# Performance work log

Measured on AMD Instinct MI355X. Metric: run time of the kernel, lower is better.

Reference implementation:

```python
"""Hybrid autoregressive decoder trunk: DEPTH interleaved layers alternating a GLA
(gated linear attention, chunked) token mixer and an HGRN2 (gated linear recurrence with
state expansion) token mixer. Every layer also runs a 4-head cross-attention into 256
memory tokens as a parallel head group of the same sub-layer. Each layer is followed by a
squared-ReLU MLP. Pre-RMSNorm everywhere, plain residual adds, one final RMSNorm.

Inputs:  x   (BATCH, SEQ, D_MODEL) float32
         mem (BATCH, MEM_LEN, D_MODEL) float32
         per-layer parameters (see setup_inputs)
Output:  (BATCH, SEQ, D_MODEL)
"""
import jax, jax.numpy as jnp
from jax import lax
import numpy as np

D_MODEL = 1024
BATCH = 4
SEQ = 8192
DEPTH = 4

MEM_LEN = 256
N_MIXERS = 2
CHUNK = 64
NORM_EPS = 1e-6
GLA_HEADS = 4
GLA_DK = (D_MODEL // 2) // GLA_HEADS
GLA_DV = D_MODEL // GLA_HEADS
GLA_GATE_RANK = 16
GLA_TAU = 16.0
HGRN_EXPAND = 128
HGRN_HEADS = D_MODEL // HGRN_EXPAND
HGRN_DF = HGRN_EXPAND
HGRN_FDIM = HGRN_HEADS * HGRN_DF
HGRN_DI = D_MODEL // HGRN_HEADS
XA_HEADS = 4
XA_DH = 128
XA_DIM = XA_HEADS * XA_DH
MLP_HIDDEN = 4 * D_MODEL
MIX_OUT_DIM = D_MODEL + XA_DIM
GLA_SPLITS = (GLA_HEADS * GLA_DK, GLA_HEADS * GLA_DK, GLA_HEADS * GLA_DV, GLA_GATE_RANK, D_MODEL, XA_DIM)
HGRN_SPLITS = (HGRN_FDIM, HGRN_FDIM, D_MODEL, D_MODEL, XA_DIM)
GLA_IN_DIM = sum(GLA_SPLITS)
HGRN_IN_DIM = sum(HGRN_SPLITS)


def rms_norm(x, gain):
    x32 = x.astype(jnp.float32)
    y = x32 * lax.rsqrt(jnp.mean(x32 * x32, axis=-1, keepdims=True) + NORM_EPS)
    return (y * gain.astype(jnp.float32)).astype(x.dtype)


def split_cols(a, sizes):
    idx = [int(v) for v in np.cumsum(sizes)[:-1]]
    return jnp.split(a, idx, axis=-1)


def chunked_gated_linear_attention(q, k, v, log_decay):
    """Causal recurrence S_t = diag(exp(log_decay_t)) S_{t-1} + k_t^T v_t, o_t = q_t S_t.
    q, k, log_decay: (B, T, H, dk); v: (B, T, H, dv); returns (B, T, H, dv) float32.
    Chunkwise form: intra-chunk exact masked decays, inter-chunk state carried by lax.scan."""
    B, T, H, dk = q.shape
    dv = v.shape[-1]
    n = T // CHUNK

    def to_chunks(a):
        return a.astype(jnp.float32).reshape(B, n, CHUNK, H, a.shape[-1]).transpose(1, 0, 3, 2, 4)

    causal = jnp.tril(jnp.ones((CHUNK, CHUNK), dtype=bool))[None, None, :, :, None]

    def step(S, inp):
        qb, kb, vb, gb = inp
        b = jnp.cumsum(gb, axis=2)
        rel = jnp.exp(jnp.where(causal, b[:, :, :, None, :] - b[:, :, None, :, :], -jnp.inf))
        attn = jnp.einsum('bhtd,bhsd,bhtsd->bhts', qb, kb, rel)
        o = (jnp.einsum('bhtd,bhdv->bhtv', qb * jnp.exp(b), S)
             + jnp.einsum('bhts,bhsv->bhtv', attn, vb))
        b_last = b[:, :, -1, :]
        S = (jnp.exp(b_last)[..., None] * S
             + jnp.einsum('bhsd,bhsv->bhdv', kb * jnp.exp(b_last[:, :, None, :] - b), vb))
        return S, o

    S0 = jnp.zeros((B, H, dk, dv), jnp.float32)
    _, o = lax.scan(step, S0, (to_chunks(q), to_chunks(k), to_chunks(v), to_chunks(log_decay)))
    return o.transpose(1, 0, 3, 2, 4).reshape(B, T, H, dv)


def gla_branch(h, w_in, w_gate2, b_gate, out_gain):
    """GLA token mixer. Returns (mixer values (B,T,D_MODEL), memory queries (B,T,XA_DIM))."""
    B, T, _ = h.shape
    q, k, v, g_lr, r, xq = split_cols(h @ w_in, GLA_SPLITS)
    q = q.reshape(B, T, GLA_HEADS, GLA_DK) * (GLA_DK ** -0.5)
    k = k.reshape(B, T, GLA_HEADS, GLA_DK)
    v = v.reshape(B, T, GLA_HEADS, GLA_DV)
    z = (g_lr @ w_gate2 + b_gate).astype(jnp.float32)
    log_alpha = (jax.nn.log_sigmoid(z) / GLA_TAU).reshape(B, T, GLA_HEADS, GLA_DK)
    o = chunked_gated_linear_attention(q, k, v, log_alpha)
    o = rms_norm(o, out_gain) * jax.nn.silu(r.astype(jnp.float32)).reshape(B, T, GLA_HEADS, GLA_DV)
    return o.reshape(B, T, D_MODEL).astype(h.dtype), xq


def hgrn2_branch(h, w_in, lower_bound, out_gain):
    """HGRN2 token mixer with forget-gate lower bound. Returns (values, memory queries)."""
    B, T, _ = h.shape
    q, f, i, g, xq = split_cols(h @ w_in, HGRN_SPLITS)
    q = jax.nn.silu(q).reshape(B, T, HGRN_HEADS, HGRN_DF) * (HGRN_DF ** -0.5)
    lb = lower_bound.astype(jnp.float32)
    forget = lb + (1.0 - lb) * jax.nn.sigmoid(f.astype(jnp.float32))
    k = (1.0 - forget).reshape(B, T, HGRN_HEADS, HGRN_DF)
    log_f = jnp.log(forget).reshape(B, T, HGRN_HEADS, HGRN_DF)
    i = i.reshape(B, T, HGRN_HEADS, HGRN_DI)
    o = chunked_gated_linear_attention(q, k, i, log_f)
    o = rms_norm(o, out_gain) * jax.nn.silu(g.astype(jnp.float32)).reshape(B, T, HGRN_HEADS, HGRN_DI)
    return o.reshape(B, T, D_MODEL).astype(h.dtype), xq


def memory_cross_attention(xq, m, w_kv):
    """4-head softmax cross-attention from every position into the memory tokens.
    xq: (B,T,XA_DIM); m: normed memory (B,MEM_LEN,D_MODEL). Returns (B,T,XA_DIM)."""
    B, T, _ = xq.shape
    km, vm = split_cols(m @ w_kv, (XA_DIM, XA_DIM))
    qh = xq.reshape(B, T, XA_HEADS, XA_DH)
    km = km.reshape(B, -1, XA_HEADS, XA_DH)
    vm = vm.reshape(B, -1, XA_HEADS, XA_DH)
    scores = jnp.einsum('bthd,bmhd->bhtm', qh, km).astype(jnp.float32) * (XA_DH ** -0.5)
    p = jax.nn.softmax(scores, axis=-1).astype(vm.dtype)
    out = jnp.einsum('bhtm,bmhd->bthd', p, vm)
    return out.reshape(B, T, XA_DIM)


def sq_relu_mlp(h, w_up, w_down):
    u = jax.nn.relu(h @ w_up)
    return (u * u) @ w_down


def setup_inputs(seed: int = 0) -> dict:
    key = jax.random.key(seed)
    ks = jax.random.split(key, 20)
    n_gla = len(range(0, DEPTH, N_MIXERS))
    n_hgrn = len(range(1, DEPTH, N_MIXERS))
    f32 = jnp.float32

    def w(k, shape, fan_in):
        return jax.random.normal(k, shape, f32) * (fan_in ** -0.5)

    def gain(k, shape):
        return 1.0 + 0.02 * jax.random.normal(k, shape, f32)

    return {
        "x": jax.random.normal(ks[0], (BATCH, SEQ, D_MODEL), f32),
        "mem": jax.random.normal(ks[1], (BATCH, MEM_LEN, D_MODEL), f32),
        "norm_mix": gain(ks[2], (DEPTH, D_MODEL)),
        "norm_mem": gain(ks[3], (DEPTH, D_MODEL)),
        "w_kv": w(ks[4], (DEPTH, D_MODEL, 2 * XA_DIM), D_MODEL),
        "w_out": w(ks[5], (DEPTH, MIX_OUT_DIM, D_MODEL), MIX_OUT_DIM),
        "norm_mlp": gain(ks[6], (DEPTH, D_MODEL)),
        "w_up": w(ks[7], (DEPTH, D_MODEL, MLP_HIDDEN), D_MODEL),
        "w_down": w(ks[8], (DEPTH, MLP_HIDDEN, D_MODEL), MLP_HIDDEN),
        "gla_w_in": w(ks[9], (n_gla, D_MODEL, GLA_IN_DIM), D_MODEL),
        "gla_w_gate2": w(ks[10], (n_gla, GLA_GATE_RANK, GLA_HEADS * GLA_DK), GLA_GATE_RANK),
        "gla_b_gate": 0.1 * jax.random.normal(ks[11], (n_gla, GLA_HEADS * GLA_DK), f32),
        "gla_out_gain": gain(ks[12], (n_gla, GLA_DV)),
        "hgrn_w_in": w(ks[13], (n_hgrn, D_MODEL, HGRN_IN_DIM), D_MODEL),
        "hgrn_lower_bounds": 0.1 * jax.random.normal(ks[14], (DEPTH, HGRN_FDIM), f32),
        "hgrn_out_gain": gain(ks[15], (n_hgrn, HGRN_DI)),
        "final_norm": gain(ks[16], (D_MODEL,)),
    }


def reference(x, mem, norm_mix, norm_mem, w_kv, w_out, norm_mlp, w_up, w_down,
              gla_w_in, gla_w_gate2, gla_b_gate, gla_out_gain,
              hgrn_w_in, hgrn_lower_bounds, hgrn_out_gain, final_norm):
    p = jax.nn.softmax(hgrn_lower_bounds.astype(jnp.float32), axis=0)
    lower_bounds = jnp.cumsum(p, axis=0) - p[0]

    for i in range(DEPTH):
        j = i // N_MIXERS
        h = rms_norm(x, norm_mix[i])
        m = rms_norm(mem, norm_mem[i])
        if i % N_MIXERS == 0:
            y_mix, xq = gla_branch(h, gla_w_in[j], gla_w_gate2[j], gla_b_gate[j], gla_out_gain[j])
        else:
            y_mix, xq = hgrn2_branch(h, hgrn_w_in[j], lower_bounds[i], hgrn_out_gain[j])
        y_mem = memory_cross_attention(xq, m, w_kv[i])
        x = x + jnp.concatenate([y_mix, y_mem.astype(y_mix.dtype)], axis=-1) @ w_out[i]
        x = x + sq_relu_mlp(rms_norm(x, norm_mlp[i]), w_up[i], w_down[i])
    return rms_norm(x, final_norm)
```

## Files before the change

### kernel.hip

```cpp
#include <hip/hip_runtime.h>
#include <hip/hip_cooperative_groups.h>
#include <cstdio>
#include <cstdint>
namespace cg = cooperative_groups;

#ifndef ONE_LAUNCH
#define ONE_LAUNCH 1
#endif

namespace pg8 {
#define PG8_LAS __attribute__((address_space(3)))
typedef unsigned short bf16_t;
typedef short bf16x8 __attribute__((ext_vector_type(8)));
typedef float f32x4 __attribute__((ext_vector_type(4)));
typedef unsigned u32x4 __attribute__((ext_vector_type(4)));
typedef unsigned u32x2 __attribute__((ext_vector_type(2)));
constexpr int BM = 256, BK = 64, HALF = 128, HTB = HALF * BK * 2, STAGE_BYTES = 8 * HTB, NXCD = 8, WGM = 8;

__host__ __device__ __forceinline__ int lds_byte(int r, int c) { const int st = (r >> 4) * 2 + (c >> 5), rr = r & 15, cc = c & 31, ob = rr * 64 + cc * 2; return st * 1024 + (ob ^ (((ob >> 9) & 1) << 5)); }
__host__ __device__ __forceinline__ void stage_rc(int b, int& R, int& C) { const int st = b / 1024, sb = b % 1024, swz = sb ^ (((sb >> 9) & 1) << 5); R = (st >> 1) * 16 + swz / 64; C = (st & 1) * 32 + (swz % 64) / 2; }
__host__ __device__ __forceinline__ int perm32(int rho) { const int n = rho >> 4, i = rho & 15; return 8 * (i >> 2) + 4 * n + (i & 3); }

struct Unit { int pm, pn; };
struct Gemm { const bf16_t* A; const bf16_t* Bt; int M, N, K, lda, perm; };

struct StaticOrder {
    int nM, nN, nwg, G, c;
    __host__ __device__ void init(int M, int N, int G_, int c_) { nM = M / BM; nN = N / BM; nwg = nM * nN; G = G_; c = c_; }
    __host__ __device__ bool next(int i, Unit& u) const {
        const long L = (long)i * G + c; if (L >= nwg) return false;
        int wgid = (int)L; { const int q = nwg / NXCD, r = nwg % NXCD, xcd = wgid % NXCD, off = wgid / NXCD; wgid = (xcd < r ? xcd * (q + 1) : r * (q + 1) + (xcd - r) * q) + off; }
        const int nig = WGM * nN, gid = wgid / nig, fm = gid * WGM, gsz = (nM - fm) < WGM ? (nM - fm) : WGM;
        u.pm = fm + ((wgid % nig) % gsz); u.pn = (wgid % nig) / gsz; return true;
    }
    __device__ __forceinline__ void a_ready(const Unit&) const {}
    __device__ __forceinline__ void done(const Unit&) const {}
};

__device__ __forceinline__ float shx(float v, int mask, int lane) { return __int_as_float(__builtin_amdgcn_ds_bpermute((lane ^ mask) << 2, __float_as_int(v))); }
typedef float f32x2_t __attribute__((ext_vector_type(2)));
typedef __bf16 bf16x2_t __attribute__((ext_vector_type(2)));
__device__ __forceinline__ unsigned cvt_pk_native(float lo, float hi) { const f32x2_t f = {lo, hi}; const bf16x2_t b = __builtin_convertvector(f, bf16x2_t); return __builtin_bit_cast(unsigned, b); }
__device__ __forceinline__ unsigned cvt_pk_bf16(float lo, float hi) { unsigned r; asm volatile("v_cvt_pk_bf16_f32 %0, %1, %2" : "=v"(r) : "v"(lo), "v"(hi)); return r; }

__device__ __forceinline__ float fsigmoid(float v) { return __builtin_amdgcn_rcpf(1.0f + __expf(-v)); }
__device__ __forceinline__ float fsilu(float v) { return v * fsigmoid(v); }
__device__ __forceinline__ float row_rstd(const float* ss, int M, int row, int fq, int lane) {
    const float* p = ss + (size_t)(4 * fq) * M + row;
    float s = (p[0] + p[M]) + (p[2 * (size_t)M] + p[3 * (size_t)M]);
    s += shx(s, 16, lane); s += shx(s, 32, lane);
    return rsqrtf(s * (1.0f / 1024.0f) + 1e-6f);
}
template <int MODE> __device__ __forceinline__ float proj_act(float v, float a) {
    if (MODE == 1) return fsilu(v);
    if (MODE == 2) { const float z = v + a; const float ls = fminf(z, 0.f) - __logf(1.0f + __expf(-fabsf(z))); return ls * 0.0625f; }
    if (MODE == 3) { const float sg = fsigmoid(v); return __logf(a + (1.0f - a) * sg); }
    if (MODE == 4) return fsilu(v) * 0.08838834764831845f;
    if (MODE == 5) { const float r = fmaxf(v, 0.f); return r * r; }
// ... 330 lines not shown
            SEG(wi, 3600, D, 512, 512, Win, 512, gmix, 1023, D, 1.f)
            SEG(wi, 3600, D, 1024, 1024, Win, 2560, gmix, 1023, D, 1.f)
            SEG(wi, 3600, D, 2064, 1024, Win, 1536, gmix, 1023, D, 1.f)
            SEG(wi, 3600, D, 3088, 512, Win, 3584, gmix, 1023, D, QS)
            SEG(wo, D, KOUT, 0, 1024, Wout, 0, og, 255, 1024, 1.f)
            SEG(wu, FF, D, 0, 4096, Wup, 0, gmlp, 1023, D, 1.f)
            SEG(wd, D, FF, 0, 1024, Wdn, 0, (const float*)nullptr, 0, 0, 1.f)
            { const int kb = r >> 3, cb = r & 7, k = kb * 64 + lane; const float* g2 = Pp->gla_w_gate2 + (size_t)j * 16 * 512 + cb * 64;
              const f32x4* wr4 = (const f32x4*)(wi + (size_t)k * 3600 + 2048); const f32x4 w0 = wr4[0], w1 = wr4[1], w2 = wr4[2], w3 = wr4[3]; const float gk = gmix[k];
              for (int c = 0; c < 64; ++c) { float s = 0.f;
#pragma unroll
                  for (int q = 0; q < 4; ++q) { s += w0[q] * g2[q * 512 + c]; s += w1[q] * g2[(4 + q) * 512 + c]; s += w2[q] * g2[(8 + q) * 512 + c]; s += w3[q] * g2[(12 + q) * 512 + c]; }
                  Win[(size_t)(1024 + cb * 64 + c) * D + k] = (bf16)f2bf(s * gk); } }
        }
    } else {
        const float* wi = Pp->hgrn_w_in + (size_t)j * D * 4608; const float* og = Pp->hgrn_out_gain + (size_t)j * 128;
        const int total = 16 * (32 + 32 + 32 + 32 + 16) + 24 * 32 + 16 * 128 + 64 * 32;
        for (int it = gw; it < total; it += ngw) { int r = it;
            SEG(wi, 4608, D, 0, 1024, Win, 0, gmix, 1023, D, 1.f)
            SEG(wi, 4608, D, 1024, 1024, Win, 1024, gmix, 1023, D, 1.f)
            SEG(wi, 4608, D, 2048, 1024, Win, 3072, gmix, 1023, D, 1.f)
            SEG(wi, 4608, D, 3072, 1024, Win, 2048, gmix, 1023, D, 1.f)
            SEG(wi, 4608, D, 4096, 512, Win, 4096, gmix, 1023, D, QS)
            SEG(wo, D, KOUT, 0, 1024, Wout, 0, og, 127, 1024, 1.f)
            SEG(wu, FF, D, 0, 4096, Wup, 0, gmlp, 1023, D, 1.f)
            { const int nblk_ = 32; transpose_item(wd, D, FF, 0, Wdn, 0, (const float*)nullptr, 0, 0, 1.f, scr, r, nblk_, lane); }
        }
    }
}
template <class PT> __device__ __forceinline__ void prologue(PT Pp, LAS unsigned char* lds, int gw, int ngw, int wave, int lane) {
    convert_layer(Pp, 0, lds, gw, ngw, wave, lane);
    { LAS float* scr = (LAS float*)(lds + wave * 16384); bf16* Wkv = (bf16*)(Pp->ws + WS_WKV);
      const int per = 16 * 32, total = 4 * per;
      for (int it = gw; it < total; it += ngw) { const int L = it / per, r = it % per;
          transpose_item(Pp->w_kv + (size_t)L * D * 1024, 1024, D, 0, Wkv + (size_t)L * 1024 * D, 0, Pp->norm_mem + (size_t)L * D, 1023, D, 1.f, scr, r, 32, lane); } }
    { float* LB = (float*)(Pp->ws + WS_LB);
      for (int c = gw * 64 + lane; c < 1024; c += ngw * 64) { const float v0 = Pp->hgrn_lb[c], v1 = Pp->hgrn_lb[1024 + c], v2 = Pp->hgrn_lb[2048 + c], v3 = Pp->hgrn_lb[3072 + c];
          const float mx = fmaxf(fmaxf(v0, v1), fmaxf(v2, v3)); const float e0 = expf(v0 - mx), e1 = expf(v1 - mx), e2 = expf(v2 - mx), e3 = expf(v3 - mx); const float inv = 1.0f / (e0 + e1 + e2 + e3);
          LB[c] = 0.f; LB[1024 + c] = e1 * inv; LB[2048 + c] = (e1 + e2) * inv; LB[3072 + c] = (e1 + e2 + e3) * inv; } }
    bf16* XB = (bf16*)(Pp->ws + WS_XB); float* SS = (float*)(Pp->ws + WS_SS); bf16* MB = (bf16*)(Pp->ws + WS_MEMB); float* SSM = (float*)(Pp->ws + WS_SSM);
    for (int m = gw; m < M + MROWS; m += ngw) {
        const bool ism = m >= M; const int row = ism ? m - M : m;
        const f32x4* xr = (const f32x4*)((ism ? Pp->mem : Pp->x) + (size_t)row * D) + lane; unsigned long long* o8 = (unsigned long long*)((ism ? MB : XB) + (size_t)row * D) + lane;
        float s = 0.f;
#pragma unroll
        for (int j = 0; j < 4; ++j) { const f32x4 v = xr[64 * j]; s += (v.x * v.x + v.y * v.y) + (v.z * v.z + v.w * v.w); o8[64 * j] = (unsigned long long)pk2(v.x, v.y) | ((unsigned long long)pk2(v.z, v.w) << 32); }
        s = wave_sum(s, lane);
        if (ism) { if (lane == 0) SSM[row] = s; }
        else if (lane < 16) SS[(size_t)lane * M + row] = lane == 0 ? s : 0.f;
    }
}
constexpr int KT_STR = 144;
constexpr int QS_STR = 272;
constexpr int L_TOT = 0;
constexpr int L_KT = 2048;
constexpr int L_VT = L_KT + 128 * KT_STR;
constexpr int L_QS = L_VT + 256 * KT_STR;
constexpr int L_KS = L_QS + 64 * QS_STR;
constexpr int L_AT = L_KS + 64 * QS_STR;
constexpr int L_RED = L_AT + 64 * KT_STR;
static_assert(L_RED + 2048 <= LDS_BYTES, "mixer LDS map");

template <bool HGRN>
__device__ __forceinline__ void chunk_cumsum(LAS unsigned char* lds, const bf16* base, int ld, int lacol, int kcol, int d, int rg, float (&bb)[16], float (&kv)[16], float& blast) {
#pragma unroll
    for (int i = 0; i < 16; ++i) { const bf16* rp = base + (size_t)(rg * 16 + i) * ld; const float la = bf2f(rp[lacol + d]); bb[i] = la; kv[i] = HGRN ? (1.0f - __expf(la)) : bf2f(rp[kcol + d]); }
#pragma unroll
    for (int i = 1; i < 16; ++i) bb[i] += bb[i - 1];
    LAS float* tot = (LAS float*)(lds + L_TOT);
    tot[rg * 128 + d] = bb[15];
    __syncthreads();
    const float t0 = tot[d], t1 = tot[128 + d], t2 = tot[256 + d], t3 = tot[384 + d];
    const float off = rg == 0 ? 0.f : (rg == 1 ? t0 : (rg == 2 ? t0 + t1 : t0 + t1 + t2));
    blast = (t0 + t1) + (t2 + t3);
#pragma unroll
    for (int i = 0; i < 16; ++i) bb[i] += off;
}
template <int DV>
__device__ __forceinline__ void load_vt(LAS unsigned char* lds, const bf16* base, int ld, int vcol, int tid) {
    constexpr int RPT = DV / 8;
    const int v = tid % DV, part = tid / DV;
    unsigned w[RPT / 2];
#pragma unroll
    for (int i = 0; i < RPT / 2; ++i) { const unsigned lo = base[(size_t)(part * RPT + 2 * i) * ld + vcol + v], hi = base[(size_t)(part * RPT + 2 * i + 1) * ld + vcol + v]; w[i] = lo | (hi << 16); }
    LAS u32x4* dst = (LAS u32x4*)(lds + L_VT + v * KT_STR + part * RPT * 2);
#pragma unroll
    for (int i = 0; i < RPT / 8; ++i) dst[i] = (u32x4){w[4 * i], w[4 * i + 1], w[4 * i + 2], w[4 * i + 3]};
}
template <int DV, bool HGRN>
__device__ __forceinline__ void pass_a(LAS unsigned char* lds, const bf16* proj, bf16* GS, float* DEC, int G, int bid, const int tid) {
    constexpr int H = HGRN ? 8 : 4, LD = HGRN ? HGRN_N : GLA_N, NTW = DV / 128;
    const int lane = tid & 63, wave = tid >> 6, g = lane >> 4, l15 = lane & 15, d = tid & 127, rg = tid >> 7;
    for (int u = bid; u < BATCH * H * NCH; u += G) {
        const int b = u / (H * NCH), h = (u / NCH) % H, n = u % NCH;
        const bf16* base = proj + (size_t)(b * T + n * CH) * LD;
        const int lacol = 1024 + h * 128, kcol = 512 + h * 128, vcol = (HGRN ? 3072 : 2560) + h * DV;
        float bb[16], kv[16], blast;
        chunk_cumsum<HGRN>(lds, base, LD, lacol, kcol, d, rg, bb, kv, blast);
        { unsigned w[8];
#pragma unroll
          for (int i = 0; i < 8; ++i) w[i] = pk2(kv[2 * i] * __expf(-bb[2 * i]), kv[2 * i + 1] * __expf(-bb[2 * i + 1]));
          LAS u32x4* dst = (LAS u32x4*)(lds + L_KT + d * KT_STR + rg * 32);
          dst[0] = (u32x4){w[0], w[1], w[2], w[3]}; dst[1] = (u32x4){w[4], w[5], w[6], w[7]}; }
        if (rg == 0) DEC[(size_t)u * 128 + d] = __expf(blast);
        load_vt<DV>(lds, base, LD, vcol, tid);
        __syncthreads();
        f32x4 acc[8][NTW];
#pragma unroll
        for (int mt = 0; mt < 8; ++mt)
#pragma unroll
            for (int nt = 0; nt < NTW; ++nt) acc[mt][nt] = (f32x4){0.f, 0.f, 0.f, 0.f};
#pragma unroll
        for (int kk = 0; kk < 2; ++kk) {
            bf16x8 bfr[NTW];
#pragma unroll
            for (int nt = 0; nt < NTW; ++nt) bfr[nt] = *(const LAS bf16x8*)(lds + L_VT + ((wave * NTW + nt) * 16 + l15) * KT_STR + (kk * 32 + 8 * g) * 2);
#pragma unroll
            for (int mt = 0; mt < 8; ++mt) { const bf16x8 afr = *(const LAS bf16x8*)(lds + L_KT + (mt * 16 + l15) * KT_STR + (kk * 32 + 8 * g) * 2);
#pragma unroll
                for (int nt = 0; nt < NTW; ++nt) acc[mt][nt] = MFMA16(afr, bfr[nt], acc[mt][nt]); }
        }
#pragma unroll
        for (int mt = 0; mt < 8; ++mt)
#pragma unroll
            for (int nt = 0; nt < NTW; ++nt) asm volatile("s_nop 7\n\ts_nop 7" : "+v"(acc[mt][nt]));
#pragma unroll
        for (int nt = 0; nt < NTW; ++nt) { bf16* gp = GS + ((size_t)u * DV + (wave * NTW + nt) * 16 + l15) * 128 + 4 * g;
#pragma unroll
            for (int mt = 0; mt < 8; ++mt) { u32x2 w; w.x = pk2(acc[mt][nt][0], acc[mt][nt][1]); w.y = pk2(acc[mt][nt][2], acc[mt][nt][3]); *(u32x2*)(gp + mt * 16) = w; } }
        __syncthreads();
    }
}
template <int DV, bool HGRN>
__device__ __forceinline__ void pass_b(bf16* GS, const float* DEC, int G, int bid, const int tid) {
    constexpr int H = HGRN ? 8 : 4, E = DV * 128, E4 = E / 4;
    const int nthreads = G * NT;
    for (int i = bid * NT + tid; i < BATCH * H * E4; i += nthreads) {
        const int bh = i / E4, e = (i % E4) * 4, d = e & 127;
        float S0 = 0.f, S1 = 0.f, S2 = 0.f, S3 = 0.f;
        u32x2* gp = (u32x2*)(GS + (size_t)bh * NCH * E + e); const f32x4* dp = (const f32x4*)(DEC + (size_t)bh * NCH * 128 + d);
        for (int n0 = 0; n0 < NCH; n0 += 8) {
            u32x2 gv[8]; f32x4 dv[8];
#pragma unroll
            for (int q = 0; q < 8; ++q) { gv[q] = gp[(size_t)(n0 + q) * (E / 4)]; dv[q] = dp[(size_t)(n0 + q) * 32]; }
#pragma unroll
            for (int q = 0; q < 8; ++q) {
                u32x2 o; o.x = pk2(S0, S1); o.y = pk2(S2, S3); gp[(size_t)(n0 + q) * (E / 4)] = o;
                S0 = dv[q].x * (S0 + __uint_as_float(gv[q].x << 16)); S1 = dv[q].y * (S1 + __uint_as_float(gv[q].x & 0xffff0000u));
                S2 = dv[q].z * (S2 + __uint_as_float(gv[q].y << 16)); S3 = dv[q].w * (S3 + __uint_as_float(gv[q].y & 0xffff0000u)); }
        }
    }
}
template <int DV, bool HGRN>
__device__ __forceinline__ void pass_c(LAS unsigned char* lds, bf16* proj, const bf16* GS, int G, int bid, const int tid) {
    constexpr int H = HGRN ? 8 : 4, LD = HGRN ? HGRN_N : GLA_N, MTW = DV / 128;
    const int lane = tid & 63, wave = tid >> 6, g = lane >> 4, l15 = lane & 15, d = tid & 127, rg = tid >> 7;
    for (int u = bid; u < BATCH * H * NCH; u += G) {
        const int b = u / (H * NCH), h = (u / NCH) % H, n = u % NCH;
        bf16* base = proj + (size_t)(b * T + n * CH) * LD;
        const int qcol = h * 128, lacol = 1024 + h * 128, kcol = 512 + h * 128, vcol = (HGRN ? 3072 : 2560) + h * DV, gcol = (HGRN ? 2048 : 1536) + h * DV;
        float bb[16], kv[16], blast;
        chunk_cumsum<HGRN>(lds, base, LD, lacol, kcol, d, rg, bb, kv, blast);
#pragma unroll
        for (int i = 0; i < 16; ++i) { const int s = rg * 16 + i; const float q = bf2f(base[(size_t)s * LD + qcol + d]);
            *(LAS bf16*)(lds + L_QS + s * QS_STR + d * 2) = (bf16)f2bf(q * __expf(bb[i]));
            *(LAS bf16*)(lds + L_KS + s * QS_STR + d * 2) = (bf16)f2bf(kv[i] * __expf(-bb[i])); }
        load_vt<DV>(lds, base, LD, vcol, tid);
        __syncthreads();
        { const int tt = wave >> 1;
#pragma unroll
          for (int si = 0; si < 2; ++si) { const int st = (wave & 1) * 2 + si; f32x4 c = (f32x4){0.f, 0.f, 0.f, 0.f};
#pragma unroll
              for (int kk = 0; kk < 4; ++kk) { const bf16x8 afr = *(const LAS bf16x8*)(lds + L_KS + (st * 16 + l15) * QS_STR + (kk * 32 + 8 * g) * 2);
                  const bf16x8 bfr = *(const LAS bf16x8*)(lds + L_QS + (tt * 16 + l15) * QS_STR + (kk * 32 + 8 * g) * 2); c = MFMA16(afr, bfr, c); }
              const int t = tt * 16 + l15, s0 = st * 16 + 4 * g;
              u32x2 w; w.x = pk2(s0 <= t ? c[0] : 0.f, s0 + 1 <= t ? c[1] : 0.f); w.y = pk2(s0 + 2 <= t ? c[2] : 0.f, s0 + 3 <= t ? c[3] : 0.f);
              *(LAS u32x2*)(lds + L_AT + t * KT_STR + s0 * 2) = w; } }
        __syncthreads();
        f32x4 acc[MTW][4];
#pragma unroll
        for (int mt = 0; mt < MTW; ++mt)
#pragma unroll
            for (int nt = 0; nt < 4; ++nt) acc[mt][nt] = (f32x4){0.f, 0.f, 0.f, 0.f};
        const int v0 = wave * MTW * 16;
#pragma unroll
        for (int kk = 0; kk < 4; ++kk) {
            bf16x8 afr[MTW];
#pragma unroll
            for (int mt = 0; mt < MTW; ++mt) afr[mt] = *(const bf16x8*)(GS + ((size_t)u * DV + v0 + mt * 16 + l15) * 128 + kk * 32 + 8 * g);
#pragma unroll
            for (int nt = 0; nt < 4; ++nt) { const bf16x8 bfr = *(const LAS bf16x8*)(lds + L_QS + (nt * 16 + l15) * QS_STR + (kk * 32 + 8 * g) * 2);
#pragma unroll
                for (int mt = 0; mt < MTW; ++mt) acc[mt][nt] = MFMA16(afr[mt], bfr, acc[mt][nt]); }
        }
#pragma unroll
        for (int kk = 0; kk < 2; ++kk) {
            bf16x8 afr[MTW];
#pragma unroll
            for (int mt = 0; mt < MTW; ++mt) afr[mt] = *(const LAS bf16x8*)(lds + L_VT + (v0 + mt * 16 + l15) * KT_STR + (kk * 32 + 8 * g) * 2);
#pragma unroll
            for (int nt = 0; nt < 4; ++nt) { const bf16x8 bfr = *(const LAS bf16x8*)(lds + L_AT + (nt * 16 + l15) * KT_STR + (kk * 32 + 8 * g) * 2);
#pragma unroll
                for (int mt = 0; mt < MTW; ++mt) acc[mt][nt] = MFMA16(afr[mt], bfr, acc[mt][nt]); }
        }
        LAS float* red = (LAS float*)(lds + L_RED);
#pragma unroll
        for (int nt = 0; nt < 4; ++nt) { float p = 0.f;
#pragma unroll
            for (int mt = 0; mt < MTW; ++mt) p += (acc[mt][nt][0] * acc[mt][nt][0] + acc[mt][nt][1] * acc[mt][nt][1]) + (acc[mt][nt][2] * acc[mt][nt][2] + acc[mt][nt][3] * acc[mt][nt][3]);
            p += pg8::shx(p, 16, lane); p += pg8::shx(p, 32, lane);
            if (g == 0) red[wave * 64 + nt * 16 + l15] = p; }
        __syncthreads();
#pragma unroll
        for (int nt = 0; nt < 4; ++nt) { const int t = nt * 16 + l15; float s = 0.f;
#pragma unroll
            for (int w = 0; w < 8; ++w) s += red[w * 64 + t];
            const float rstd = rsqrtf(s * (1.0f / DV) + EPS);
            bf16* rowp = base + (size_t)t * LD;
#pragma unroll
            for (int mt = 0; mt < MTW; ++mt) { const int v = v0 + mt * 16 + 4 * g; const u32x2 gt = *(const u32x2*)(rowp + gcol + v);
                u32x2 w; w.x = pk2(acc[mt][nt][0] * rstd * __uint_as_float(gt.x << 16), acc[mt][nt][1] * rstd * __uint_as_float(gt.x & 0xffff0000u));
                w.y = pk2(acc[mt][nt][2] * rstd * __uint_as_float(gt.y << 16), acc[mt][nt][3] * rstd * __uint_as_float(gt.y & 0xffff0000u));
                *(u32x2*)(rowp + vcol + v) = w; } }
        __syncthreads();
    }
}
constexpr int KL_STR = 272, VL_STR = 528, L_KL = 0, L_VL = 256 * KL_STR;
static_assert(L_VL + 128 * VL_STR <= LDS_BYTES, "xattn LDS map");
__device__ __forceinline__ void xattn(LAS unsigned char* lds, bf16* proj, int LD, int xcol, const bf16* KM, const bf16* VMT, int G, int bid, const int tid) {
    const int lane = tid & 63, wave = tid >> 6, g = lane >> 4, l15 = lane & 15;
    for (int w = bid; w < 256; w += G) {
        const int pair = w >> 4, sub = w & 15, b = pair >> 2, h = pair & 3;
        __syncthreads();
#pragma unroll
        for (int i = 0; i < 8; ++i) { const int c = tid + i * NT, m = c >> 4, part = c & 15;
            *(LAS u32x4*)(lds + L_KL + m * KL_STR + part * 16) = *(const u32x4*)(KM + (size_t)(b * 256 + m) * 512 + h * 128 + part * 8); }
#pragma unroll
        for (int i = 0; i < 8; ++i) { const int c = tid + i * NT, dd = c >> 5, part = c & 31;
            *(LAS u32x4*)(lds + L_VL + dd * VL_STR + part * 16) = *(const u32x4*)(VMT + ((size_t)b * 512 + h * 128 + dd) * 256 + part * 8); }
        __syncthreads();
        for (int tile = 0; tile < 4; ++tile) {
            const int r0 = b * T + (sub * 4 + tile) * 128 + wave * 16;
            bf16* qp = proj + (size_t)(r0 + l15) * LD + xcol + h * 128;
            bf16x8 qf[4];
#pragma unroll
            for (int kk = 0; kk < 4; ++kk) qf[kk] = *(const bf16x8*)(qp + kk * 32 + 8 * g);
            f32x4 sc[16];
#pragma unroll
            for (int mt = 0; mt < 16; ++mt) { f32x4 c = (f32x4){0.f, 0.f, 0.f, 0.f};
#pragma unroll
                for (int kk = 0; kk < 4; ++kk) { const bf16x8 afr = *(const LAS bf16x8*)(lds + L_KL + (mt * 16 + l15) * KL_STR + (kk * 32 + 8 * g) * 2); c = MFMA16(afr, qf[kk], c); }
                sc[mt] = c; }
            float mx = -1e30f;
#pragma unroll
            for (int mt = 0; mt < 16; ++mt) mx = fmaxf(mx, fmaxf(fmaxf(sc[mt][0], sc[mt][1]), fmaxf(sc[mt][2], sc[mt][3])));
            mx = fmaxf(mx, pg8::shx(mx, 16, lane)); mx = fmaxf(mx, pg8::shx(mx, 32, lane));
            float sum = 0.f;
#pragma unroll
            for (int mt = 0; mt < 16; ++mt) {
#pragma unroll
                for (int j = 0; j < 4; ++j) { const float p = __expf(sc[mt][j] - mx); sc[mt][j] = p; sum += p; } }
            sum += pg8::shx(sum, 16, lane); sum += pg8::shx(sum, 32, lane);
            const float inv = 1.0f / sum;
            f32x4 oa[8];
#pragma unroll
            for (int dt = 0; dt < 8; ++dt) oa[dt] = (f32x4){0.f, 0.f, 0.f, 0.f};
#pragma unroll
            for (int kb = 0; kb < 8; ++kb) {
                union { bf16x8 v; unsigned u[4]; } pb;
                pb.u[0] = pk2(sc[2 * kb][0], sc[2 * kb][1]); pb.u[1] = pk2(sc[2 * kb][2], sc[2 * kb][3]); pb.u[2] = pk2(sc[2 * kb + 1][0], sc[2 * kb + 1][1]); pb.u[3] = pk2(sc[2 * kb + 1][2], sc[2 * kb + 1][3]);
#pragma unroll
                for (int dt = 0; dt < 8; ++dt) { union { bf16x8 v; u32x2 h[2]; } pa; const LAS unsigned char* vp = lds + L_VL + (dt * 16 + l15) * VL_STR + (kb * 32 + 4 * g) * 2;
                    pa.h[0] = *(const LAS u32x2*)vp; pa.h[1] = *(const LAS u32x2*)(vp + 32); oa[dt] = MFMA16(pa.v, pb.v, oa[dt]); }
            }
#pragma unroll
            for (int dt = 0; dt < 8; ++dt) { u32x2 o; o.x = pk2(oa[dt][0] * inv, oa[dt][1] * inv); o.y = pk2(oa[dt][2] * inv, oa[dt][3] * inv); *(u32x2*)(qp + dt * 16 + 4 * g) = o; }
        }
    }
    __syncthreads();
}
__device__ __forceinline__ void final_norm(float* out, const float* SS, const float* gain, int gw, int ngw, int lane) {
    f32x4 gv[4];
#pragma unroll
    for (int j = 0; j < 4; ++j) gv[j] = ((const f32x4*)gain)[lane + 64 * j];
    for (int m = gw; m < M; m += ngw) {
        float s = lane < 16 ? SS[(size_t)lane * M + m] : 0.f; s = wave_sum(s, lane);
        const float rstd = rsqrtf(s * (1.0f / D) + EPS);
        f32x4* xr = (f32x4*)(out + (size_t)m * D) + lane;
#pragma unroll
        for (int j = 0; j < 4; ++j) { f32x4 v = xr[64 * j]; v = v * rstd * gv[j]; xr[64 * j] = v; }
    }
}

struct Args { Ptrs P; int ph_lo, ph_hi; };
constexpr int N_PHASES = 2 + 7 * DEPTH;
__global__ void __launch_bounds__(NT, 2) fwd_kernel(Args a) {
    extern __shared__ __attribute__((aligned(16))) unsigned char lds_raw[];
#if ONE_LAUNCH
    cg::grid_group grid = cg::this_grid();
    { volatile LAS unsigned* st = (volatile LAS unsigned*)((LAS unsigned char*)lds_raw + LDS_BARST); int t0_ = threadIdx.x; if (t0_ == 0) { st[0] = 0u; st[1] = 0u; } __syncthreads();
      (void)xcd_barrier_post((unsigned*)(a.P.ws + WS_CTL), st, t0_); }
#define SEAM() do { XcdBarrier xb_; xb_.bar = (unsigned*)(ws + WS_CTL); xb_.x = xb_xcc_id(); xb_.st = (volatile LAS unsigned*)(lds + LDS_BARST); xcd_barrier(xb_, tid); if (ph == 0) grid.sync(); } while (0)
#else
#define SEAM() do {} while (0)
#endif
    const int ph_lo = a.ph_lo, ph_hi = a.ph_hi;
    const int wave0 = __builtin_amdgcn_readfirstlane(threadIdx.x >> 6);
    for (int ph = ph_lo; ph < ph_hi; ++ph) {
        const __attribute__((address_space(4))) Args* ap = (const __attribute__((address_space(4))) Args*)__builtin_amdgcn_kernarg_segment_ptr();
        asm volatile("" : "+s"(ap));
        int zero_ = 0; asm volatile("" : "+v"(zero_));
        int tid = wave0 * 64 + (int)__builtin_amdgcn_mbcnt_hi(~0u, __builtin_amdgcn_mbcnt_lo(~0u, (unsigned)zero_)); asm volatile("" : "+v"(tid));
        LAS unsigned char* lds = (LAS unsigned char*)lds_raw;
        const int lane = tid & 63, wave = __builtin_amdgcn_readfirstlane(tid >> 6);
        int G = gridDim.x, bid = blockIdx.x; asm volatile("" : "+s"(G), "+s"(bid));
        const int gw = bid * NWAVES + wave, ngw = G * NWAVES;
        unsigned char* ws = ap->P.ws;
        float* SS = (float*)(ws + WS_SS); bf16* XB = (bf16*)(ws + WS_XB); bf16* GS = (bf16*)(ws + WS_XB); bf16* PROJ = (bf16*)(ws + WS_PROJ);
        int ngemm = 0;
        int L = 0, sp = 0; bool hg = false;
        if (ph == 0) { prologue(&ap->P, lds, gw, ngw, wave, lane); }
        else if (ph == N_PHASES - 1) { final_norm(ap->P.out, SS, ap->P.final_norm, gw, ngw, lane); }
        else {
            L = (ph - 1) / 7; sp = (ph - 1) % 7; hg = (L & 1);
            const int LD = hg ? HGRN_N : GLA_N;
            if (sp == 0) ngemm = (L == 0) ? 2 : 1;
            else if (sp == 1) {
                float* DEC = (float*)(ws + WS_DEC);
                if (hg) pass_a<128, true>(lds, PROJ, GS, DEC, G, bid, tid); else pass_a<256, false>(lds, PROJ, GS, DEC, G, bid, tid);
                xattn(lds, PROJ, LD, hg ? 4096 : 3584, (const bf16*)(ws + WS_KM) + (size_t)L * 1024 * 512, (const bf16*)(ws + WS_VMT) + (size_t)L * 4 * 512 * 256, G, bid, tid);
                if (L + 1 < DEPTH) { convert_layer(&ap->P, L + 1, lds, gw, ngw, wave, lane); }
            } else if (sp == 2) {
                const float* DEC = (const float*)(ws + WS_DEC);
                if (hg) pass_b<128, true>(GS, DEC, G, bid, tid); else pass_b<256, false>(GS, DEC, G, bid, tid);
            } else if (sp == 3) {
                if (hg) pass_c<128, true>(lds, PROJ, GS, G, bid, tid); else pass_c<256, false>(lds, PROJ, GS, G, bid, tid);
            } else ngemm = 1;
        }
        for (int rep = 0; rep < ngemm; ++rep) {
            unsigned char* wb = ws + WS_WT + (size_t)(L & 1) * WT_BUF;
            const int LD = hg ? HGRN_N : GLA_N;
            pg8::Gemm g; pg8::EpiAll E; E.hgrn = hg ? 1 : 0; E.M = M; E.aux = nullptr; E.xin = nullptr; E.xout = nullptr;
            if (sp == 0 && ngemm == 2 && rep == 0) {
                g.A = (const bf16*)(ws + WS_MEMB); g.Bt = (const bf16*)(ws + WS_WKV); g.M = MROWS; g.N = 4096; g.K = D; g.lda = D; g.perm = 0;
                E.kind = 3; E.ldc = 0; E.O = (bf16*)(ws + WS_KM); E.ss = (const float*)(ws + WS_SSM); E.xout = (float*)(ws + WS_VMT);
            } else if (sp == 0) {
                g.A = XB; g.Bt = (const bf16*)(wb + WT_IN); g.M = M; g.N = LD; g.K = D; g.lda = D; g.perm = 1;
                E.kind = 0; E.ldc = LD; E.O = PROJ; E.ss = SS; E.aux = hg ? (const float*)(ws + WS_LB) + (size_t)L * 1024 : ap->P.gla_b_gate + (size_t)(L >> 1) * 512;
            } else if (sp == 4) {
                g.A = PROJ + (hg ? 3072 : 2560); g.Bt = (const bf16*)(wb + WT_OUT); g.M = M; g.N = D; g.K = KOUT; g.lda = LD; g.perm = 0;
                E.kind = 2; E.ldc = D; E.O = XB; E.ss = SS; E.xin = (L == 0) ? ap->P.x : ap->P.out; E.xout = ap->P.out;
            } else if (sp == 5) {
                g.A = XB; g.Bt = (const bf16*)(wb + WT_UP); g.M = M; g.N = FF; g.K = D; g.lda = D; g.perm = 1;
                E.kind = 1; E.ldc = FF; E.O = PROJ; E.ss = SS;
            } else {
                g.A = PROJ; g.Bt = (const bf16*)(wb + WT_DOWN); g.M = M; g.N = D; g.K = FF; g.lda = FF; g.perm = 0;
                E.kind = 2; E.ldc = D; E.O = XB; E.ss = SS; E.xin = ap->P.out; E.xout = ap->P.out;
            }
            pg8::StaticOrder S; S.init(g.M, g.N, G, bid);
            pg8::gemm_phase<pg8::EpiAll, pg8::StaticOrder, true, true>(lds, g, S, E, tid);
        }
        if (ph + 1 < ph_hi) { SEAM(); }
    }
}

extern "C" void kernel_launch(void* const* d_in, const int* in_sizes, int n_in, void* d_out, int out_size, void* d_ws, size_t ws_size, hipStream_t stream) {
    static int grid = 0;
    if (grid == 0) {
        if (n_in != 17 || out_size != M * D || ws_size < WS_END) { fprintf(stderr, "kernel_launch: unexpected shapes (n_in %d out %d ws %zu)\n", n_in, out_size, ws_size); grid = -1; return; }
        int dev = 0, cus = 0, per_cu = 0;
        hipGetDevice(&dev); hipDeviceGetAttribute(&cus, hipDeviceAttributeMultiprocessorCount, dev);
        if (hipFuncSetAttribute((const void*)fwd_kernel, hipFuncAttributeMaxDynamicSharedMemorySize, LDS_BYTES) != hipSuccess) { fprintf(stderr, "kernel_launch: hipFuncSetAttribute failed\n"); grid = -1; return; }
        if (hipOccupancyMaxActiveBlocksPerMultiprocessor(&per_cu, (const void*)fwd_kernel, NT, LDS_BYTES) != hipSuccess || per_cu < 1) { fprintf(stderr, "kernel_launch: occupancy query says %d\n", per_cu); per_cu = 1; }
        (void)hipGetLastError();
        grid = cus * per_cu;
        if (grid > 256) grid = 256;
        grid = (grid / 16) * 16;
        fprintf(stderr, "kernel_launch: grid %d (cus %d per_cu %d)\n", grid, cus, per_cu);
    }
    if (grid <= 0) return;
#if ONE_LAUNCH
    if (hipMemsetAsync((char*)d_ws + WS_CTL, 0, CTL_BYTES, stream) != hipSuccess) { fprintf(stderr, "kernel_launch: memset failed\n"); return; }
#endif
    Args a{};
    const float** pp = (const float**)&a.P;
    for (int i = 0; i < 17; ++i) pp[i] = (const float*)d_in[i];
    a.P.out = (float*)d_out; a.P.ws = (unsigned char*)d_ws;
#if ONE_LAUNCH
    a.ph_lo = 0; a.ph_hi = N_PHASES;
    void* args[] = {&a};
    hipError_t e = hipLaunchCooperativeKernel((const void*)fwd_kernel, dim3(grid), dim3(NT), args, LDS_BYTES, stream);
    if (e != hipSuccess) fprintf(stderr, "kernel_launch: cooperative launch failed: %s (grid %d)\n", hipGetErrorString(e), grid);
#else
    for (int ph = 0; ph < N_PHASES; ++ph) { a.ph_lo = ph; a.ph_hi = ph + 1; hipLaunchKernelGGL(fwd_kernel, dim3(grid), dim3(NT), LDS_BYTES, stream, a); }
#endif
}
// ... 1 lines not shown
```

Before: 6.123 ms.

## Prefetch next chunk's inputs into registers and stage via LDS in mixer passes

Result: faster. 5.595 ms (-8.6%).

```diff
diff --git a/kernel.hip b/kernel.hip
--- a/kernel.hip
+++ b/kernel.hip
@@ -4,6 +4,9 @@
 #include <cstdint>
 namespace cg = cooperative_groups;
 
+#ifndef EXP
+#define EXP 0
+#endif
 #ifndef ONE_LAUNCH
 #define ONE_LAUNCH 1
 #endif
@@ -440,58 +443,91 @@
 }
 constexpr int KT_STR = 144;
 constexpr int QS_STR = 272;
+constexpr int VS_STR = 528;
 constexpr int L_TOT = 0;
-constexpr int L_KT = 2048;
-constexpr int L_VT = L_KT + 128 * KT_STR;
-constexpr int L_QS = L_VT + 256 * KT_STR;
+constexpr int L_LA = 2048;
+constexpr int L_QS = L_LA + 64 * QS_STR;
 constexpr int L_KS = L_QS + 64 * QS_STR;
-constexpr int L_AT = L_KS + 64 * QS_STR;
-constexpr int L_RED = L_AT + 64 * KT_STR;
-static_assert(L_RED + 2048 <= LDS_BYTES, "mixer LDS map");
-
-template <bool HGRN>
-__device__ __forceinline__ void chunk_cumsum(LAS unsigned char* lds, const bf16* base, int ld, int lacol, int kcol, int d, int rg, float (&bb)[16], float (&kv)[16], float& blast) {
-#pragma unroll
-    for (int i = 0; i < 16; ++i) { const bf16* rp = base + (size_t)(rg * 16 + i) * ld; const float la = bf2f(rp[lacol + d]); bb[i] = la; kv[i] = HGRN ? (1.0f - __expf(la)) : bf2f(rp[kcol + d]); }
+constexpr int L_VS = L_KS + 64 * QS_STR;
+constexpr int L_VT = L_VS + 64 * VS_STR;
+constexpr int L_KT = L_VT + 256 * KT_STR;
+constexpr int L_AT = L_KT;
+constexpr int L_RED = L_KT + 128 * KT_STR;
+static_assert(L_RED + 2048 <= LDS_BYTES - 64, "mixer LDS map");
+
+template <int DV>
+__device__ __forceinline__ void load_raw_v(const bf16* base, int ld, int vcol, int tid, u32x4 (&rv)[DV / 64]) {
+#pragma unroll
+    for (int i = 0; i < DV / 64; ++i) { const int c = tid + i * NT, row = c / (DV / 8), part = c % (DV / 8); rv[i] = *(const u32x4*)(base + (size_t)row * ld + vcol + part * 8); }
+}
+template <int DV>
+__device__ __forceinline__ void store_raw_v(LAS unsigned char* lds, int tid, const u32x4 (&rv)[DV / 64]) {
+#pragma unroll
+    for (int i = 0; i < DV / 64; ++i) { const int c = tid + i * NT, row = c / (DV / 8), part = c % (DV / 8); *(LAS u32x4*)(lds + L_VS + row * VS_STR + part * 16) = rv[i]; }
+}
+__device__ __forceinline__ void load_raw128(const bf16* base, int ld, int col, int tid, u32x4 (&r)[2]) {
+#pragma unroll
+    for (int i = 0; i < 2; ++i) { const int c = tid + i * NT; r[i] = *(const u32x4*)(base + (size_t)(c >> 4) * ld + col + (c & 15) * 8); }
+}
+__device__ __forceinline__ void store_raw128(LAS unsigned char* lds, int off, int tid, const u32x4 (&r)[2]) {
+#pragma unroll
+    for (int i = 0; i < 2; ++i) { const int c = tid + i * NT; *(LAS u32x4*)(lds + off + (c >> 4) * QS_STR + (c & 15) * 16) = r[i]; }
+}
+template <int DV>
+__device__ __forceinline__ void transpose_v(LAS unsigned char* lds, int tid) {
+    constexpr int RPT = DV / 8;
+    const int v = tid % DV, part = tid / DV;
+    unsigned w[RPT / 2];
+#pragma unroll
+    for (int i = 0; i < RPT / 2; ++i) { const unsigned lo = *(const LAS bf16*)(lds + L_VS + (part * RPT + 2 * i) * VS_STR + v * 2), hi = *(const LAS bf16*)(lds + L_VS + (part * RPT + 2 * i + 1) * VS_STR + v * 2); w[i] = lo | (hi << 16); }
+    LAS u32x4* dst = (LAS u32x4*)(lds + L_VT + v * KT_STR + part * RPT * 2);
+#pragma unroll
+    for (int i = 0; i < RPT / 8; ++i) dst[i] = (u32x4){w[4 * i], w[4 * i + 1], w[4 * i + 2], w[4 * i + 3]};
+}
+__device__ __forceinline__ void cumsum_local(LAS unsigned char* lds, int d, int rg, float (&bb)[16]) {
+#pragma unroll
+    for (int i = 0; i < 16; ++i) bb[i] = bf2f(*(const LAS bf16*)(lds + L_LA + (rg * 16 + i) * QS_STR + d * 2));
+}
+__device__ __forceinline__ void cumsum_scan(LAS unsigned char* lds, int d, int rg, float (&bb)[16]) {
 #pragma unroll
     for (int i = 1; i < 16; ++i) bb[i] += bb[i - 1];
-    LAS float* tot = (LAS float*)(lds + L_TOT);
-    tot[rg * 128 + d] = bb[15];
-    __syncthreads();
+    ((LAS float*)(lds + L_TOT))[rg * 128 + d] = bb[15];
+}
+__device__ __forceinline__ void cumsum_finish(LAS unsigned char* lds, int d, int rg, float (&bb)[16], float& blast) {
+    const LAS float* tot = (const LAS float*)(lds + L_TOT);
     const float t0 = tot[d], t1 = tot[128 + d], t2 = tot[256 + d], t3 = tot[384 + d];
     const float off = rg == 0 ? 0.f : (rg == 1 ? t0 : (rg == 2 ? t0 + t1 : t0 + t1 + t2));
     blast = (t0 + t1) + (t2 + t3);
 #pragma unroll
     for (int i = 0; i < 16; ++i) bb[i] += off;
 }
-template <int DV>
-__device__ __forceinline__ void load_vt(LAS unsigned char* lds, const bf16* base, int ld, int vcol, int tid) {
-    constexpr int RPT = DV / 8;
-    const int v = tid % DV, part = tid / DV;
-    unsigned w[RPT / 2];
-#pragma unroll
-    for (int i = 0; i < RPT / 2; ++i) { const unsigned lo = base[(size_t)(part * RPT + 2 * i) * ld + vcol + v], hi = base[(size_t)(part * RPT + 2 * i + 1) * ld + vcol + v]; w[i] = lo | (hi << 16); }
-    LAS u32x4* dst = (LAS u32x4*)(lds + L_VT + v * KT_STR + part * RPT * 2);
-#pragma unroll
-    for (int i = 0; i < RPT / 8; ++i) dst[i] = (u32x4){w[4 * i], w[4 * i + 1], w[4 * i + 2], w[4 * i + 3]};
-}
 template <int DV, bool HGRN>
 __device__ __forceinline__ void pass_a(LAS unsigned char* lds, const bf16* proj, bf16* GS, float* DEC, int G, int bid, const int tid) {
-    constexpr int H = HGRN ? 8 : 4, LD = HGRN ? HGRN_N : GLA_N, NTW = DV / 128;
+    constexpr int H = HGRN ? 8 : 4, LD = HGRN ? HGRN_N : GLA_N, NTW = DV / 128, NU = BATCH * H * NCH;
     const int lane = tid & 63, wave = tid >> 6, g = lane >> 4, l15 = lane & 15, d = tid & 127, rg = tid >> 7;
-    for (int u = bid; u < BATCH * H * NCH; u += G) {
-        const int b = u / (H * NCH), h = (u / NCH) % H, n = u % NCH;
-        const bf16* base = proj + (size_t)(b * T + n * CH) * LD;
-        const int lacol = 1024 + h * 128, kcol = 512 + h * 128, vcol = (HGRN ? 3072 : 2560) + h * DV;
+    u32x4 rla[2], rk[2], rv[DV / 64];
+    int u = bid;
+    if (u < NU) { const int b = u / (H * NCH), h = (u / NCH) % H, n = u % NCH; const bf16* base = proj + (size_t)(b * T + n * CH) * LD;
+        load_raw128(base, LD, 1024 + h * 128, tid, rla); if (!HGRN) load_raw128(base, LD, 512 + h * 128, tid, rk); load_raw_v<DV>(base, LD, (HGRN ? 3072 : 2560) + h * DV, tid, rv); }
+    for (; u < NU; u += G) {
+        store_raw128(lds, L_LA, tid, rla); if (!HGRN) store_raw128(lds, L_KS, tid, rk); store_raw_v<DV>(lds, tid, rv);
+        __syncthreads();
+        { const int un = u + G; if (un < NU) { const int b = un / (H * NCH), h = (un / NCH) % H, n = un % NCH; const bf16* base = proj + (size_t)(b * T + n * CH) * LD;
+            load_raw128(base, LD, 1024 + h * 128, tid, rla); if (!HGRN) load_raw128(base, LD, 512 + h * 128, tid, rk); load_raw_v<DV>(base, LD, (HGRN ? 3072 : 2560) + h * DV, tid, rv); } }
         float bb[16], kv[16], blast;
-        chunk_cumsum<HGRN>(lds, base, LD, lacol, kcol, d, rg, bb, kv, blast);
+        cumsum_local(lds, d, rg, bb);
+#pragma unroll
+        for (int i = 0; i < 16; ++i) kv[i] = HGRN ? (1.0f - __expf(bb[i])) : bf2f(*(const LAS bf16*)(lds + L_KS + (rg * 16 + i) * QS_STR + d * 2));
+        cumsum_scan(lds, d, rg, bb);
+        transpose_v<DV>(lds, tid);
+        __syncthreads();
+        cumsum_finish(lds, d, rg, bb, blast);
         { unsigned w[8];
 #pragma unroll
           for (int i = 0; i < 8; ++i) w[i] = pk2(kv[2 * i] * __expf(-bb[2 * i]), kv[2 * i + 1] * __expf(-bb[2 * i + 1]));
           LAS u32x4* dst = (LAS u32x4*)(lds + L_KT + d * KT_STR + rg * 32);
           dst[0] = (u32x4){w[0], w[1], w[2], w[3]}; dst[1] = (u32x4){w[4], w[5], w[6], w[7]}; }
         if (rg == 0) DEC[(size_t)u * 128 + d] = __expf(blast);
-        load_vt<DV>(lds, base, LD, vcol, tid);
         __syncthreads();
         f32x4 acc[8][NTW];
 #pragma unroll
@@ -516,8 +552,8 @@
         for (int nt = 0; nt < NTW; ++nt) { bf16* gp = GS + ((size_t)u * DV + (wave * NTW + nt) * 16 + l15) * 128 + 4 * g;
 #pragma unroll
             for (int mt = 0; mt < 8; ++mt) { u32x2 w; w.x = pk2(acc[mt][nt][0], acc[mt][nt][1]); w.y = pk2(acc[mt][nt][2], acc[mt][nt][3]); *(u32x2*)(gp + mt * 16) = w; } }
-        __syncthreads();
-    }
+    }
+    __syncthreads();
 }
 template <int DV, bool HGRN>
 __device__ __forceinline__ void pass_b(bf16* GS, const float* DEC, int G, int bid, const int tid) {
@@ -541,19 +577,37 @@
 }
 template <int DV, bool HGRN>
 __device__ __forceinline__ void pass_c(LAS unsigned char* lds, bf16* proj, const bf16* GS, int G, int bid, const int tid) {
-    constexpr int H = HGRN ? 8 : 4, LD = HGRN ? HGRN_N : GLA_N, MTW = DV / 128;
+    constexpr int H = HGRN ? 8 : 4, LD = HGRN ? HGRN_N : GLA_N, MTW = DV / 128, NU = BATCH * H * NCH;
     const int lane = tid & 63, wave = tid >> 6, g = lane >> 4, l15 = lane & 15, d = tid & 127, rg = tid >> 7;
-    for (int u = bid; u < BATCH * H * NCH; u += G) {
+    const int v0 = wave * MTW * 16;
+    u32x4 rla[2], rq[2], rk[2], rv[DV / 64];
+    int u = bid;
+    if (u < NU) { const int b = u / (H * NCH), h = (u / NCH) % H, n = u % NCH; const bf16* base = proj + (size_t)(b * T + n * CH) * LD;
+        load_raw128(base, LD, 1024 + h * 128, tid, rla); load_raw128(base, LD, h * 128, tid, rq); if (!HGRN) load_raw128(base, LD, 512 + h * 128, tid, rk); load_raw_v<DV>(base, LD, (HGRN ? 3072 : 2560) + h * DV, tid, rv); }
+    for (; u < NU; u += G) {
         const int b = u / (H * NCH), h = (u / NCH) % H, n = u % NCH;
         bf16* base = proj + (size_t)(b * T + n * CH) * LD;
-        const int qcol = h * 128, lacol = 1024 + h * 128, kcol = 512 + h * 128, vcol = (HGRN ? 3072 : 2560) + h * DV, gcol = (HGRN ? 2048 : 1536) + h * DV;
+        const int vcol = (HGRN ? 3072 : 2560) + h * DV, gcol = (HGRN ? 2048 : 1536) + h * DV;
+        store_raw128(lds, L_LA, tid, rla); store_raw128(lds, L_QS, tid, rq); if (!HGRN) store_raw128(lds, L_KS, tid, rk); store_raw_v<DV>(lds, tid, rv);
+        __syncthreads();
+        bf16x8 sfr[4][MTW];
+#pragma unroll
+        for (int kk = 0; kk < 4; ++kk)
+#pragma unroll
+            for (int mt = 0; mt < MTW; ++mt) sfr[kk][mt] = *(const bf16x8*)(GS + ((size_t)u * DV + v0 + mt * 16 + l15) * 128 + kk * 32 + 8 * g);
+        { const int un = u + G; if (un < NU) { const int b2 = un / (H * NCH), h2 = (un / NCH) % H, n2 = un % NCH; const bf16* nb = proj + (size_t)(b2 * T + n2 * CH) * LD;
+            load_raw128(nb, LD, 1024 + h2 * 128, tid, rla); load_raw128(nb, LD, h2 * 128, tid, rq); if (!HGRN) load_raw128(nb, LD, 512 + h2 * 128, tid, rk); load_raw_v<DV>(nb, LD, (HGRN ? 3072 : 2560) + h2 * DV, tid, rv); } }
         float bb[16], kv[16], blast;
-        chunk_cumsum<HGRN>(lds, base, LD, lacol, kcol, d, rg, bb, kv, blast);
-#pragma unroll
-        for (int i = 0; i < 16; ++i) { const int s = rg * 16 + i; const float q = bf2f(base[(size_t)s * LD + qcol + d]);
-            *(LAS bf16*)(lds + L_QS + s * QS_STR + d * 2) = (bf16)f2bf(q * __expf(bb[i]));
-            *(LAS bf16*)(lds + L_KS + s * QS_STR + d * 2) = (bf16)f2bf(kv[i] * __expf(-bb[i])); }
-        load_vt<DV>(lds, base, LD, vcol, tid);
+        cumsum_local(lds, d, rg, bb);
+#pragma unroll
+        for (int i = 0; i < 16; ++i) kv[i] = HGRN ? (1.0f - __expf(bb[i])) : bf2f(*(const LAS bf16*)(lds + L_KS + (rg * 16 + i) * QS_STR + d * 2));
+        cumsum_scan(lds, d, rg, bb);
+        transpose_v<DV>(lds, tid);
+        __syncthreads();
+        cumsum_finish(lds, d, rg, bb, blast);
+#pragma unroll
+        for (int i = 0; i < 16; ++i) { const int s = rg * 16 + i; LAS bf16* qa = (LAS bf16*)(lds + L_QS + s * QS_STR + d * 2); LAS bf16* ka = (LAS bf16*)(lds + L_KS + s * QS_STR + d * 2);
+            const float q = bf2f(*qa); *qa = (bf16)f2bf(q * __expf(bb[i])); *ka = (bf16)f2bf(kv[i] * __expf(-bb[i])); }
         __syncthreads();
         { const int tt = wave >> 1;
 #pragma unroll
@@ -564,22 +618,23 @@
               const int t = tt * 16 + l15, s0 = st * 16 + 4 * g;
               u32x2 w; w.x = pk2(s0 <= t ? c[0] : 0.f, s0 + 1 <= t ? c[1] : 0.f); w.y = pk2(s0 + 2 <= t ? c[2] : 0.f, s0 + 3 <= t ? c[3] : 0.f);
               *(LAS u32x2*)(lds + L_AT + t * KT_STR + s0 * 2) = w; } }
+        u32x2 gt[4][MTW];
+#pragma unroll
+        for (int nt = 0; nt < 4; ++nt)
+#pragma unroll
+            for (int mt = 0; mt < MTW; ++mt) gt[nt][mt] = *(const u32x2*)(base + (size_t)(nt * 16 + l15) * LD + gcol + v0 + mt * 16 + 4 * g);
         __syncthreads();
         f32x4 acc[MTW][4];
 #pragma unroll
         for (int mt = 0; mt < MTW; ++mt)
 #pragma unroll
             for (int nt = 0; nt < 4; ++nt) acc[mt][nt] = (f32x4){0.f, 0.f, 0.f, 0.f};
-        const int v0 = wave * MTW * 16;
 #pragma unroll
         for (int kk = 0; kk < 4; ++kk) {
-            bf16x8 afr[MTW];
-#pragma unroll
-            for (int mt = 0; mt < MTW; ++mt) afr[mt] = *(const bf16x8*)(GS + ((size_t)u * DV + v0 + mt * 16 + l15) * 128 + kk * 32 + 8 * g);
 #pragma unroll
             for (int nt = 0; nt < 4; ++nt) { const bf16x8 bfr = *(const LAS bf16x8*)(lds + L_QS + (nt * 16 + l15) * QS_STR + (kk * 32 + 8 * g) * 2);
 #pragma unroll
-                for (int mt = 0; mt < MTW; ++mt) acc[mt][nt] = MFMA16(afr[mt], bfr, acc[mt][nt]); }
+                for (int mt = 0; mt < MTW; ++mt) acc[mt][nt] = MFMA16(sfr[kk][mt], bfr, acc[mt][nt]); }
         }
 #pragma unroll
         for (int kk = 0; kk < 2; ++kk) {
@@ -606,15 +661,16 @@
             const float rstd = rsqrtf(s * (1.0f / DV) + EPS);
             bf16* rowp = base + (size_t)t * LD;
 #pragma unroll
-            for (int mt = 0; mt < MTW; ++mt) { const int v = v0 + mt * 16 + 4 * g; const u32x2 gt = *(const u32x2*)(rowp + gcol + v);
-                u32x2 w; w.x = pk2(acc[mt][nt][0] * rstd * __uint_as_float(gt.x << 16), acc[mt][nt][1] * rstd * __uint_as_float(gt.x & 0xffff0000u));
-                w.y = pk2(acc[mt][nt][2] * rstd * __uint_as_float(gt.y << 16), acc[mt][nt][3] * rstd * __uint_as_float(gt.y & 0xffff0000u));
+            for (int mt = 0; mt < MTW; ++mt) { const int v = v0 + mt * 16 + 4 * g; const u32x2 gg = gt[nt][mt];
+                u32x2 w; w.x = pk2(acc[mt][nt][0] * rstd * __uint_as_float(gg.x << 16), acc[mt][nt][1] * rstd * __uint_as_float(gg.x & 0xffff0000u));
+                w.y = pk2(acc[mt][nt][2] * rstd * __uint_as_float(gg.y << 16), acc[mt][nt][3] * rstd * __uint_as_float(gg.y & 0xffff0000u));
                 *(u32x2*)(rowp + vcol + v) = w; } }
-        __syncthreads();
-    }
+    }
+    __syncthreads();
 }
 constexpr int KL_STR = 272, VL_STR = 528, L_KL = 0, L_VL = 256 * KL_STR;
 static_assert(L_VL + 128 * VL_STR <= LDS_BYTES, "xattn LDS map");
+template <bool DRY = false>
 __device__ __forceinline__ void xattn(LAS unsigned char* lds, bf16* proj, int LD, int xcol, const bf16* KM, const bf16* VMT, int G, int bid, const int tid) {
     const int lane = tid & 63, wave = tid >> 6, g = lane >> 4, l15 = lane & 15;
     for (int w = bid; w < 256; w += G) {
@@ -662,7 +718,7 @@
                     pa.h[0] = *(const LAS u32x2*)vp; pa.h[1] = *(const LAS u32x2*)(vp + 32); oa[dt] = MFMA16(pa.v, pb.v, oa[dt]); }
             }
 #pragma unroll
-            for (int dt = 0; dt < 8; ++dt) { u32x2 o; o.x = pk2(oa[dt][0] * inv, oa[dt][1] * inv); o.y = pk2(oa[dt][2] * inv, oa[dt][3] * inv); *(u32x2*)(qp + dt * 16 + 4 * g) = o; }
+            for (int dt = 0; dt < 8; ++dt) { u32x2 o; o.x = pk2(oa[dt][0] * inv, oa[dt][1] * inv); o.y = pk2(oa[dt][2] * inv, oa[dt][3] * inv); if (!DRY || o.x == 0x12345678u) *(u32x2*)(qp + dt * 16 + 4 * g) = o; }
         }
     }
     __syncthreads();
@@ -724,12 +780,13 @@
             } else if (sp == 3) {
                 if (hg) pass_c<128, true>(lds, PROJ, GS, G, bid, tid); else pass_c<256, false>(lds, PROJ, GS, G, bid, tid);
             } else ngemm = 1;
-        }
-        for (int rep = 0; rep < ngemm; ++rep) {
+            if (EXP == 2 && (sp == 0 || sp == 5)) ngemm += 8;
+        }
+        for (int rep = 0; rep < (ngemm & 7) * (ngemm >= 8 ? 2 : 1); ++rep) {
             unsigned char* wb = ws + WS_WT + (size_t)(L & 1) * WT_BUF;
             const int LD = hg ? HGRN_N : GLA_N;
             pg8::Gemm g; pg8::EpiAll E; E.hgrn = hg ? 1 : 0; E.M = M; E.aux = nullptr; E.xin = nullptr; E.xout = nullptr;
-            if (sp == 0 && ngemm == 2 && rep == 0) {
+            if (sp == 0 && (ngemm & 7) == 2 && (rep & 7) == 0 && rep < 8) {
                 g.A = (const bf16*)(ws + WS_MEMB); g.Bt = (const bf16*)(ws + WS_WKV); g.M = MROWS; g.N = 4096; g.K = D; g.lda = D; g.perm = 0;
                 E.kind = 3; E.ldc = 0; E.O = (bf16*)(ws + WS_KM); E.ss = (const float*)(ws + WS_SSM); E.xout = (float*)(ws + WS_VMT);
             } else if (sp == 0) {
```
